# Kernel tuning notes

Measured on AMD Instinct MI355X. Metric: run time of the kernel, lower is better.

The kernel has to match this reference:

```python
"""Streaming hybrid encoder trunk (YOCO-style dual path), DEPTH layers.

Layers 0..N_A-1 : chunked gMLP spatial-gating token mixer + squared-ReLU MLP.
Layers N_A..DEPTH-1 : chunked band attention (own chunk + 8 previous chunks of
    64 frames) with learned clipped relative-position bias, all attending to ONE
    shared K/V computed from the residual stream after the last gMLP layer.
Every sub-layer uses sandwich RMSNorm: x + post_norm(f(pre_norm(x))).
All mixing is chunk-causal with CHUNK = 64.

Inputs: x (BATCH, SEQ, D_MODEL) float32 plus parameters. Output: (BATCH, SEQ, D_MODEL).
"""
import jax, jax.numpy as jnp
from jax import lax

D_MODEL = 1024
BATCH = 4
SEQ = 4096
DEPTH = 4

CHUNK = 64
N_A_LAYERS = DEPTH // 2
N_B_LAYERS = DEPTH - N_A_LAYERS
GMLP_BLOCK = 128
GMLP_WIDTH = D_MODEL
GMLP_GROUPS = 8
GMLP_GROUP_DIM = GMLP_WIDTH // GMLP_GROUPS
ATTN_HEADS = 16
HEAD_DIM = D_MODEL // ATTN_HEADS
LEFT_CHUNKS = 8
BAND_CHUNKS = LEFT_CHUNKS + 1
BAND = BAND_CHUNKS * CHUNK
REL_CLIP = 256
FFN_HIDDEN = 4 * D_MODEL
RMS_EPS = 1e-6
LN_EPS = 1e-5
NEG_INF = -1e30


def rms_norm(x, g):
    xf = x.astype(jnp.float32)
    y = xf * lax.rsqrt(jnp.mean(xf * xf, axis=-1, keepdims=True) + RMS_EPS)
    return (y * g.astype(jnp.float32)).astype(x.dtype)


def layer_norm(x, g, b):
    xf = x.astype(jnp.float32)
    mu = jnp.mean(xf, axis=-1, keepdims=True)
    xc = xf - mu
    var = jnp.mean(xc * xc, axis=-1, keepdims=True)
    y = xc * lax.rsqrt(var + LN_EPS) * g.astype(jnp.float32) + b.astype(jnp.float32)
    return y.astype(x.dtype)


def gmlp_spatial_gating(h, w_in, ln_g, ln_b, w_s, b_s, w_out):
    """u * (W_s v + b) per 128-frame block and per channel group.
    h: (B,S,D); w_in: (D,2W); w_s: (G,128,128); b_s: (G,128); w_out: (W,D)."""
    bsz, seq, _ = h.shape
    nblk = seq // GMLP_BLOCK
    uv = jax.nn.gelu(h @ w_in)
    u, v = jnp.split(uv, 2, axis=-1)
    v = layer_norm(v, ln_g, ln_b)
    v = v.reshape(bsz, nblk, GMLP_BLOCK, GMLP_GROUPS, GMLP_GROUP_DIM)
    chunk_id = jnp.arange(GMLP_BLOCK) // CHUNK
    mask = chunk_id[:, None] >= chunk_id[None, :]
    w_masked = jnp.where(mask[None], w_s, jnp.zeros((), w_s.dtype))
    sv = jnp.einsum('gij,bnjgd->bnigd', w_masked, v)
    sv = sv + jnp.transpose(b_s)[None, None, :, :, None]
    gate = sv.reshape(bsz, seq, GMLP_WIDTH)
    return (u * gate) @ w_out


def shared_kv_band(h, kv_norm_g, w_k, w_v):
    """Shared K/V from the stream, gathered into per-chunk 9-chunk key bands.
    Returns k_band, v_band: (B,NC,BAND,H,Dh); valid: (NC,BAND) bool."""
    bsz, seq, _ = h.shape
    nc = seq // CHUNK
    hn = rms_norm(h, kv_norm_g)
    k = (hn @ w_k).reshape(bsz, nc, CHUNK, ATTN_HEADS, HEAD_DIM)
    v = (hn @ w_v).reshape(bsz, nc, CHUNK, ATTN_HEADS, HEAD_DIM)

    def band(t):
        tp = jnp.pad(t, ((0, 0), (LEFT_CHUNKS, 0), (0, 0), (0, 0), (0, 0)))
        tb = jnp.stack([tp[:, o:o + nc] for o in range(BAND_CHUNKS)], axis=2)
        return tb.reshape(bsz, nc, BAND, ATTN_HEADS, HEAD_DIM)

    key_chunk = jnp.arange(nc)[:, None] + jnp.arange(BAND_CHUNKS)[None, :] - LEFT_CHUNKS
    valid = jnp.repeat(key_chunk >= 0, CHUNK, axis=1)
    return band(k), band(v), valid


def relative_bias(table):
    """table: (H, 2*REL_CLIP+1) -> bias (H, CHUNK, BAND); distance = query pos - key pos."""
    q_pos = jnp.arange(CHUNK)[:, None] + LEFT_CHUNKS * CHUNK
    k_pos = jnp.arange(BAND)[None, :]
    idx = jnp.clip(q_pos - k_pos, -REL_CLIP, REL_CLIP) + REL_CLIP
    return table[:, idx]


def chunk_band_attention(h, w_q, rel_table, w_o, k_band, v_band, valid):
    """Each 64-frame query chunk attends to its own chunk and the 8 previous chunks."""
    bsz, seq, _ = h.shape
    nc = seq // CHUNK
    q = (h @ w_q).reshape(bsz, nc, CHUNK, ATTN_HEADS, HEAD_DIM)
    s = jnp.einsum('bcqhd,bckhd->bchqk', q, k_band).astype(jnp.float32)
    s = s * (HEAD_DIM ** -0.5) + relative_bias(rel_table).astype(jnp.float32)[None, None]
    s = jnp.where(valid[None, :, None, None, :], s, NEG_INF)
    p = jax.nn.softmax(s, axis=-1).astype(h.dtype)
    o = jnp.einsum('bchqk,bckhd->bcqhd', p, v_band).reshape(bsz, seq, D_MODEL)
    return o @ w_o


def sq_relu_mlp(h, w_up, w_down):
    return jnp.square(jax.nn.relu(h @ w_up)) @ w_down


def setup_inputs(seed: int = 0) -> dict:
    key = jax.random.key(seed)
    ks = jax.random.split(key, 16)
    nrm = jax.random.normal
    D, W, G, H = D_MODEL, GMLP_WIDTH, GMLP_GROUPS, ATTN_HEADS
    return {
        "x": nrm(ks[0], (BATCH, SEQ, D), jnp.float32),
        "norm_g": 1.0 + 0.1 * nrm(ks[1], (DEPTH, 4, D), jnp.float32),
        "a_w_in": nrm(ks[2], (N_A_LAYERS, D, 2 * W), jnp.float32) * D ** -0.5,
        "a_ln_g": 1.0 + 0.1 * nrm(ks[3], (N_A_LAYERS, W), jnp.float32),
        "a_ln_b": 0.02 * nrm(ks[4], (N_A_LAYERS, W), jnp.float32),
        "a_w_s": nrm(ks[5], (N_A_LAYERS, G, GMLP_BLOCK, GMLP_BLOCK), jnp.float32) * GMLP_BLOCK ** -0.5,
        "a_b_s": 1.0 + 0.1 * nrm(ks[6], (N_A_LAYERS, G, GMLP_BLOCK), jnp.float32),
        "a_w_out": nrm(ks[7], (N_A_LAYERS, W, D), jnp.float32) * W ** -0.5,
        "kv_norm_g": 1.0 + 0.1 * nrm(ks[8], (D,), jnp.float32),
        "w_k": nrm(ks[9], (D, D), jnp.float32) * D ** -0.5,
        "w_v": nrm(ks[10], (D, D), jnp.float32) * D ** -0.5,
        "b_w_q": nrm(ks[11], (N_B_LAYERS, D, D), jnp.float32) * D ** -0.5,
        "b_rel_bias": 0.5 * nrm(ks[12], (N_B_LAYERS, H, 2 * REL_CLIP + 1), jnp.float32),
        "b_w_o": nrm(ks[13], (N_B_LAYERS, D, D), jnp.float32) * D ** -0.5,
        "w_up": nrm(ks[14], (DEPTH, D, FFN_HIDDEN), jnp.float32) * D ** -0.5,
        "w_down": nrm(ks[15], (DEPTH, FFN_HIDDEN, D), jnp.float32) * FFN_HIDDEN ** -0.5,
    }


def reference(x, norm_g, a_w_in, a_ln_g, a_ln_b, a_w_s, a_b_s, a_w_out,
              kv_norm_g, w_k, w_v, b_w_q, b_rel_bias, b_w_o, w_up, w_down):
    h = x
    k_band = v_band = valid = None
    for layer in range(DEPTH):
        g = norm_g[layer]
        if layer < N_A_LAYERS:
            m = gmlp_spatial_gating(rms_norm(h, g[0]), a_w_in[layer], a_ln_g[layer],
                                    a_ln_b[layer], a_w_s[layer], a_b_s[layer], a_w_out[layer])
        else:
            if layer == N_A_LAYERS:
                k_band, v_band, valid = shared_kv_band(h, kv_norm_g, w_k, w_v)
            j = layer - N_A_LAYERS
            m = chunk_band_attention(rms_norm(h, g[0]), b_w_q[j], b_rel_bias[j], b_w_o[j],
                                     k_band, v_band, valid)
        h = h + rms_norm(m, g[1])
        f = sq_relu_mlp(rms_norm(h, g[2]), w_up[layer], w_down[layer])
        h = h + rms_norm(f, g[3])
    return h
```

## Files before the change

### kernel.hip

```cpp
#include <hip/hip_runtime.h>
#include <hip/hip_cooperative_groups.h>
#include <cstdio>
#include <cstdint>
namespace cg = cooperative_groups;
__device__ __forceinline__ int opaque_lane() { int l = __builtin_amdgcn_mbcnt_hi(~0u, __builtin_amdgcn_mbcnt_lo(~0u, 0u)); asm volatile("" : "+v"(l)); return l; }
template <class T> __device__ __forceinline__ T* opaque_ptr(T* p) { asm volatile("" : "+s"(p)); return p; }
namespace pg8 {
#define PG8_LAS __attribute__((address_space(3)))
typedef unsigned short bf16_t;
typedef short bf16x8 __attribute__((ext_vector_type(8)));
typedef float f32x4 __attribute__((ext_vector_type(4)));
typedef unsigned u32x4 __attribute__((ext_vector_type(4)));
constexpr int BM = 256, BK = 64, HALF = 128, HTB = HALF * BK * 2  , STAGE_BYTES = 8 * HTB, NXCD = 8, WGM = 8;

__host__ __device__ __forceinline__ int lds_byte(int r, int c) { const int st = (r >> 4) * 2 + (c >> 5), rr = r & 15, cc = c & 31, ob = rr * 64 + cc * 2; return st * 1024 + (ob ^ (((ob >> 9) & 1) << 5)); }
__host__ __device__ __forceinline__ void stage_rc(int b, int& R, int& C) { const int st = b / 1024, sb = b % 1024, swz = sb ^ (((sb >> 9) & 1) << 5); R = (st >> 1) * 16 + swz / 64; C = (st & 1) * 32 + (swz % 64) / 2; }
__host__ __device__ __forceinline__ int perm32(int rho) { const int n = rho >> 4, i = rho & 15; return 8 * (i >> 2) + 4 * n + (i & 3); }

struct Unit { int pm, pn; };
struct Gemm { const bf16_t* A; const bf16_t* Bt; int M, N, K; };

struct StaticOrder {
    int nM, nN, nwg, G, c;
    __host__ __device__ void init(int M, int N, int G_, int c_) { nM = M / BM; nN = N / BM; nwg = nM * nN; G = G_; c = c_; }
// ... 117 lines not shown
                if (fq == 0) psq[(size_t)row * 16 + u.pn * 4 + wc] = s;
            }
    }
};
template <class Epi, class Sched, bool ALIGN_EPI = false, bool SP2 = false>
__device__ __forceinline__ void gemm_phase(PG8_LAS unsigned char* lds, const Gemm g, const Sched& S, const Epi& E, const int wid) {
    const int lane = opaque_lane(), tid = wid * 64 + lane, wr = wid >> 2, wc = wid & 3, fr = lane & 15, fq = lane >> 4;
    const int K = g.K, nt = K / BK;
    unsigned voffA[2], voffB[2];
#pragma unroll
    for (int i = 0; i < 2; ++i) { int R, C; stage_rc(tid * 16 + i * 8192, R, C); const int Rb = Epi::PERM ? ((R & ~31) + perm32(R & 31)) : R;
        voffA[i] = (unsigned)(R * K + C) * 2u; voffB[i] = (unsigned)(Rb * K + C) * 2u; }
    const size_t kstep = (size_t)(BK * 2);
    const size_t hstep = (size_t)HALF * K * 2;
    const size_t tstep = 2 * hstep;
    const unsigned ldsw = (unsigned)wid * 1024u;
    const int aoff = lds_byte(wr * 64 + fr, fq * 8), boff = lds_byte(wc * 32 + fr, fq * 8);
#define PG8_SA(b, h) (((b) * 2 + (h)) * HTB)
#define PG8_SB(b, h) ((4 + (b) * 2 + (h)) * HTB)
#define PG8_STAGE(bufoff, gbase, voff) do { _Pragma("unroll") for (int _i = 0; _i < 2; ++_i) \
        __builtin_amdgcn_global_load_lds((const unsigned*)((const char*)(gbase) + (voff)[_i]), (PG8_LAS unsigned*)(lds + (bufoff) + ldsw + _i * 8192), 16, 0, 0); } while (0)
#define PG8_LDA(dst, b, h) do { _Pragma("unroll") for (int m = 0; m < 4; ++m) _Pragma("unroll") for (int k = 0; k < 2; ++k) dst[m][k] = *(const PG8_LAS bf16x8*)(lds + PG8_SA(b, h) + aoff + m * 2048 + k * 1024); } while (0)
#define PG8_LDB(dst, b, h) do { _Pragma("unroll") for (int n = 0; n < 2; ++n) _Pragma("unroll") for (int k = 0; k < 2; ++k) dst[n][k] = *(const PG8_LAS bf16x8*)(lds + PG8_SB(b, h) + boff + n * 2048 + k * 1024); } while (0)
#define PG8_MMA(ai, bj, At, Bt) do { __builtin_amdgcn_s_setprio(1); _Pragma("unroll") for (int m = 0; m < 4; ++m) _Pragma("unroll") for (int n = 0; n < 2; ++n) _Pragma("unroll") for (int k = 0; k < 2; ++k) \
        acc[ai][bj][m][n] = __builtin_amdgcn_mfma_f32_16x16x32_bf16(Bt[n][k], At[m][k], acc[ai][bj][m][n], 0, 0, 0); __builtin_amdgcn_s_setprio(0); } while (0)
#define PG8_WAIT_V(n) asm volatile("s_waitcnt vmcnt(" #n ")" ::: "memory")
#define PG8_WAIT_L(n) asm volatile("s_waitcnt lgkmcnt(" #n ")" ::: "memory")
#define PG8_BAR __builtin_amdgcn_s_barrier()
#define PG8_SCHED __builtin_amdgcn_sched_barrier(0)
    Unit cur, nxt; int ui = 0;
    if (!S.next(0, cur)) return;
    f32x4 acc[2][2][4][2];
#pragma unroll
    for (int a = 0; a < 2; ++a)
#pragma unroll
        for (int b = 0; b < 2; ++b)
#pragma unroll
            for (int m = 0; m < 4; ++m)
#pragma unroll
                for (int n = 0; n < 2; ++n) acc[a][b][m][n] = (f32x4){0.f, 0.f, 0.f, 0.f};
    bf16x8 At[4][2], B0[2][2], B1[2][2];
    const char* cA = (const char*)g.A + (size_t)cur.pm * tstep; const char* cB = (const char*)g.Bt + (size_t)cur.pn * tstep;
    S.a_ready(cur);
    if constexpr (SP2) {
        PG8_STAGE(PG8_SB(0, 0), cB, voffB); PG8_STAGE(PG8_SB(0, 1), cB + hstep, voffB); PG8_STAGE(PG8_SA(0, 0), cA, voffA); PG8_STAGE(PG8_SA(0, 1), cA + hstep, voffA);
        if (wr == 1) PG8_BAR;
        PG8_WAIT_V(2); PG8_BAR;
        PG8_STAGE(PG8_SB(1, 0), cB + kstep, voffB); PG8_STAGE(PG8_SA(1, 0), cA + kstep, voffA); PG8_STAGE(PG8_SB(1, 1), cB + hstep + kstep, voffB);
        PG8_WAIT_V(6); PG8_BAR;
    } else {
        PG8_STAGE(PG8_SB(0, 0), cB, voffB); PG8_STAGE(PG8_SA(0, 0), cA, voffA); PG8_STAGE(PG8_SB(0, 1), cB + hstep, voffB); PG8_STAGE(PG8_SA(0, 1), cA + hstep, voffA);
        if (wr == 1) PG8_BAR;
        PG8_WAIT_V(4); PG8_BAR;
        PG8_STAGE(PG8_SB(1, 0), cB + kstep, voffB); PG8_STAGE(PG8_SA(1, 0), cA + kstep, voffA); PG8_STAGE(PG8_SB(1, 1), cB + hstep + kstep, voffB);
        PG8_WAIT_V(6); PG8_BAR;
    }
    for (;;) {
        const bool has_next = S.next(ui + 1, nxt);
        const char* nA = has_next ? (const char*)g.A + (size_t)nxt.pm * tstep : cA; const char* nB = has_next ? (const char*)g.Bt + (size_t)nxt.pn * tstep : cB;
        for (int t = 0; t < nt; t += 2) {
            const bool last = (t == nt - 2);
            const char* a1 = cA + (size_t)(t + 1) * kstep;
            const char* a2 = last ? nA : cA + (size_t)(t + 2) * kstep; const char* b2 = last ? nB : cB + (size_t)(t + 2) * kstep;
            const char* a3 = a2 + kstep; const char* b3 = b2 + kstep;
            if (last && has_next) S.a_ready(nxt);
            if constexpr (SP2) {
            PG8_LDB(B0, 0, 0); PG8_LDB(B1, 0, 1); PG8_SCHED; PG8_LDA(At, 0, 0); PG8_STAGE(PG8_SA(1, 1), a1 + hstep, voffA);
            PG8_WAIT_V(8); PG8_WAIT_L(0); PG8_BAR; PG8_MMA(0, 0, At, B0); PG8_MMA(0, 1, At, B1); PG8_BAR; PG8_SCHED;
            PG8_LDA(At, 0, 1); PG8_STAGE(PG8_SB(0, 0), b2, voffB); PG8_STAGE(PG8_SB(0, 1), b2 + hstep, voffB); PG8_STAGE(PG8_SA(0, 0), a2, voffA);
            PG8_WAIT_V(8); PG8_WAIT_L(0); PG8_BAR; PG8_MMA(1, 0, At, B0); PG8_MMA(1, 1, At, B1); PG8_BAR; PG8_SCHED;
            PG8_LDB(B0, 1, 0); PG8_LDB(B1, 1, 1); PG8_SCHED; PG8_LDA(At, 1, 0); PG8_STAGE(PG8_SA(0, 1), a2 + hstep, voffA);
            PG8_WAIT_V(8); PG8_WAIT_L(0); PG8_BAR; PG8_MMA(0, 0, At, B0); PG8_MMA(0, 1, At, B1); PG8_BAR; PG8_SCHED;
            PG8_LDA(At, 1, 1); PG8_STAGE(PG8_SB(1, 0), b3, voffB); PG8_STAGE(PG8_SB(1, 1), b3 + hstep, voffB); PG8_STAGE(PG8_SA(1, 0), a3, voffA);
            PG8_WAIT_V(8); PG8_WAIT_L(0); PG8_BAR; PG8_MMA(1, 0, At, B0); PG8_MMA(1, 1, At, B1); PG8_BAR; PG8_SCHED;
            } else {
            PG8_LDB(B0, 0, 0); PG8_SCHED; PG8_LDA(At, 0, 0); PG8_STAGE(PG8_SA(1, 1), a1 + hstep, voffA);
            PG8_WAIT_L(8); PG8_BAR; PG8_WAIT_L(0); PG8_MMA(0, 0, At, B0); PG8_BAR; PG8_SCHED;
            PG8_LDB(B1, 0, 1); PG8_STAGE(PG8_SB(0, 0), b2, voffB);
            PG8_BAR; PG8_WAIT_L(0); PG8_MMA(0, 1, At, B1); PG8_BAR;
            PG8_LDA(At, 0, 1); PG8_STAGE(PG8_SA(0, 0), a2, voffA);
            PG8_BAR; PG8_WAIT_L(0); PG8_MMA(1, 0, At, B0); PG8_BAR; PG8_SCHED;
            PG8_STAGE(PG8_SB(0, 1), b2 + hstep, voffB);
            PG8_WAIT_V(6); PG8_BAR; PG8_MMA(1, 1, At, B1); PG8_BAR;
            PG8_LDB(B0, 1, 0); PG8_SCHED; PG8_LDA(At, 1, 0); PG8_STAGE(PG8_SA(0, 1), a2 + hstep, voffA);
            PG8_WAIT_L(8); PG8_BAR; PG8_WAIT_L(0); PG8_MMA(0, 0, At, B0); PG8_BAR; PG8_SCHED;
            PG8_LDB(B1, 1, 1); PG8_STAGE(PG8_SB(1, 0), b3, voffB);
            PG8_BAR; PG8_WAIT_L(0); PG8_MMA(0, 1, At, B1); PG8_BAR;
            PG8_LDA(At, 1, 1); PG8_STAGE(PG8_SA(1, 0), a3, voffA);
            PG8_BAR; PG8_WAIT_L(0); PG8_MMA(1, 0, At, B0); PG8_BAR; PG8_SCHED;
            PG8_STAGE(PG8_SB(1, 1), b3 + hstep, voffB);
            PG8_WAIT_V(6); PG8_BAR; PG8_MMA(1, 1, At, B1); PG8_BAR;
            }
        }
        if constexpr (ALIGN_EPI) { if (wr == 0) PG8_BAR; }
        if constexpr (!Epi::AFTER_DRAIN) { E(acc, cur, wr, wc, fr, fq); S.done(cur); }
        if (!has_next) break;
#pragma unroll
        for (int a = 0; a < 2; ++a)
#pragma unroll
            for (int b = 0; b < 2; ++b)
#pragma unroll
                for (int m = 0; m < 4; ++m)
#pragma unroll
                    for (int n = 0; n < 2; ++n) acc[a][b][m][n] = (f32x4){0.f, 0.f, 0.f, 0.f};
        cur = nxt; cA = nA; cB = nB; ++ui;
        if constexpr (ALIGN_EPI) { if (wr == 1) PG8_BAR; }
    }
    PG8_WAIT_V(0);
    if constexpr (!ALIGN_EPI) { if (wr == 0) PG8_BAR; }
    PG8_BAR;
    if constexpr (Epi::AFTER_DRAIN) { E.fused(acc, cur, wr, wc, fr, fq, lds, wid, lane); S.done(cur); }
#undef PG8_SA
#undef PG8_SB
#undef PG8_STAGE
#undef PG8_LDA
#undef PG8_LDB
#undef PG8_MMA
#undef PG8_WAIT_V
#undef PG8_WAIT_L
#undef PG8_BAR
#undef PG8_SCHED
}
}

#define LAS __attribute__((address_space(3)))
typedef unsigned short bf16_t;
typedef float f32x4 __attribute__((ext_vector_type(4)));
typedef float f32x16 __attribute__((ext_vector_type(16)));
typedef unsigned u32x4 __attribute__((ext_vector_type(4)));
typedef unsigned u32x2 __attribute__((ext_vector_type(2)));
typedef short bf16x8 __attribute__((ext_vector_type(8)));
constexpr int D = 1024, SEQ = 4096, NBATCH = 4, M = NBATCH * SEQ, FF = 4096, NH = 16;
constexpr size_t MiB = 1u << 20;
constexpr size_t WS_RSTD = 0, WS_PSQ = 1 * MiB, WS_LNS = 2 * MiB, WS_LNQ = 2 * MiB + 512 * 1024;
constexpr size_t WS_WA = 4 * MiB, WS_WB = 10 * MiB, WS_WUP = 12 * MiB, WS_WDN = 20 * MiB;
constexpr size_t WS_HB = 28 * MiB, WS_T = 60 * MiB, WS_U = 60 * MiB, WS_VT = 92 * MiB, WS_UG = 124 * MiB, WS_Q = 60 * MiB, WS_O = 92 * MiB;
constexpr size_t WS_K = 188 * MiB, WS_VTA = 220 * MiB, WS_END = 252 * MiB;
constexpr size_t WS_BAR = 3 * MiB, BAR_ZERO_BYTES = 16384;
constexpr int LDS_BYTES = 147456, LDS_MISC = 131072 + 512;
constexpr float LOG2E = 1.4426950408889634f;
constexpr float QSCALE = 0.125f * LOG2E;

__device__ __forceinline__ float wave_sum(float v) {
#pragma unroll
    for (int o = 1; o < 64; o <<= 1) v += __shfl_xor(v, o);
    return v;
}
__device__ __forceinline__ unsigned pk2(float lo, float hi) { return pg8::cvt_pk_bf16(lo, hi); }
__device__ __forceinline__ float bflo(unsigned w) { return __uint_as_float(w << 16); }
__device__ __forceinline__ float bfhi(unsigned w) { return __uint_as_float(w & 0xffff0000u); }

__device__ __forceinline__ void transpose_item(const float* W, const float* gain, int K, int N, bf16_t* WT, LAS float* scr, int item, int lane) {
    const int nblk = N / 32, kb = item / nblk, nb = item % nblk, k0 = 64 * kb, n0 = 32 * nb;
#pragma unroll 8
    for (int i = 0; i < 32; ++i) { const int kk = 2 * i + (lane >> 5); float w = W[(size_t)(k0 + kk) * N + n0 + (lane & 31)]; if (gain) w *= gain[k0 + kk]; scr[kk * 33 + (lane & 31)] = w; }
    asm volatile("s_waitcnt lgkmcnt(0)" ::: "memory");
    const int c = lane & 7;
#pragma unroll
    for (int j = 0; j < 4; ++j) { const int n = (lane >> 3) + 8 * j; const LAS float* s = scr + (8 * c) * 33 + n;
        u32x4 o; o.x = pk2(s[0 * 33], s[1 * 33]); o.y = pk2(s[2 * 33], s[3 * 33]); o.z = pk2(s[4 * 33], s[5 * 33]); o.w = pk2(s[6 * 33], s[7 * 33]);
        *(u32x4*)(WT + (size_t)(n0 + n) * K + k0 + 8 * c) = o; }
    asm volatile("s_waitcnt lgkmcnt(0)" ::: "memory");
}
__device__ __forceinline__ void convert_job(const float* W, const float* gain, int K, int N, bf16_t* WT, int off, LAS float* scr, int gw, int NGW, int lane) {
    const int nitems = (K / 64) * (N / 32);
    int it0 = gw - off; if (it0 < 0) it0 += NGW;
    for (int it = it0; it < nitems; it += NGW) transpose_item(W, gain, K, N, WT, scr, it, lane);
}

struct Params {
    const float *x, *norm_g, *a_w_in, *a_ln_g, *a_ln_b, *a_w_s, *a_b_s, *a_w_out, *kv_norm_g, *w_k, *w_v, *b_w_q, *b_rel, *b_w_o, *w_up, *w_down;
    float* out; unsigned char* ws;
};

__device__ __forceinline__ void convert_layer(const Params& P, int layer, LAS float* scr, int gw, int NGW, int lane) {
    unsigned char* ws = opaque_ptr(P.ws);
    const float* g = P.norm_g + (size_t)layer * 4 * D;
    const int q1 = NGW / 4;
    if (layer < 2) {
        convert_job(P.a_w_in + (size_t)layer * D * 2048, g, D, 2048, (bf16_t*)(ws + WS_WA), 0, scr, gw, NGW, lane);
        convert_job(P.a_w_out + (size_t)layer * D * D, nullptr, D, D, (bf16_t*)(ws + WS_WB), 2 * q1, scr, gw, NGW, lane);
    } else {
        const int j = layer - 2;
        convert_job(P.b_w_q + (size_t)j * D * D, g, D, D, (bf16_t*)(ws + WS_WA), 0, scr, gw, NGW, lane);
        if (layer == 2) {
            convert_job(P.w_k, P.kv_norm_g, D, D, (bf16_t*)(ws + WS_WA) + (size_t)D * D, q1, scr, gw, NGW, lane);
            convert_job(P.w_v, P.kv_norm_g, D, D, (bf16_t*)(ws + WS_WA) + (size_t)2 * D * D, 2 * q1, scr, gw, NGW, lane);
        }
        convert_job(P.b_w_o + (size_t)j * D * D, nullptr, D, D, (bf16_t*)(ws + WS_WB), 3 * q1, scr, gw, NGW, lane);
    }
    convert_job(P.w_up + (size_t)layer * D * FF, g + 2 * D, D, FF, (bf16_t*)(ws + WS_WUP), 0, scr, gw, NGW, lane);
    convert_job(P.w_down + (size_t)layer * FF * D, nullptr, FF, D, (bf16_t*)(ws + WS_WDN), 0, scr, gw, NGW, lane);
}

__device__ __forceinline__ void rowpass0(int gw, int NGW, int lane, const float* x, bf16_t* hb, float* rstd) {
    for (int row = gw; row < M; row += NGW) {
        f32x4 hv[4]; float s = 0.f;
#pragma unroll
        for (int j = 0; j < 4; ++j) { hv[j] = *(const f32x4*)(x + (size_t)row * D + 4 * lane + 256 * j); s += (hv[j][0] * hv[j][0] + hv[j][1] * hv[j][1]) + (hv[j][2] * hv[j][2] + hv[j][3] * hv[j][3]); }
        const float rh = 1.0f / sqrtf(wave_sum(s) * (1.0f / D) + 1e-6f);
        if (lane == 0) rstd[row] = rh;
#pragma unroll
        for (int j = 0; j < 4; ++j) { u32x2 w; w.x = pk2(hv[j][0], hv[j][1]); w.y = pk2(hv[j][2], hv[j][3]); *(u32x2*)(hb + (size_t)row * D + 4 * lane + 256 * j) = w; }
    }
}
__device__ __forceinline__ void rowpass(int gw, int NGW, int lane, const float* hin, float* hout, bf16_t* hbm, const float* psq, const float* g, float* rstd) {
    for (int row = gw; row < M; row += NGW) {
        const float mq = lane < 16 ? psq[(size_t)row * 16 + lane] : 0.f;
        u32x2 mr[4]; f32x4 hv[4], gv[4];
#pragma unroll
        for (int j = 0; j < 4; ++j) { const size_t o = (size_t)row * D + 4 * lane + 256 * j; mr[j] = *(const u32x2*)(hbm + o); hv[j] = *(const f32x4*)(hin + o); gv[j] = *(const f32x4*)(g + 4 * lane + 256 * j); }
        const float rm = 1.0f / sqrtf(wave_sum(mq) * (1.0f / D) + 1e-6f);
        float s = 0.f;
#pragma unroll
        for (int j = 0; j < 4; ++j) {
            f32x4 mv; mv[0] = bflo(mr[j].x); mv[1] = bfhi(mr[j].x); mv[2] = bflo(mr[j].y); mv[3] = bfhi(mr[j].y);
            hv[j] = hv[j] + mv * rm * gv[j];
            s += (hv[j][0] * hv[j][0] + hv[j][1] * hv[j][1]) + (hv[j][2] * hv[j][2] + hv[j][3] * hv[j][3]);
            *(f32x4*)(hout + (size_t)row * D + 4 * lane + 256 * j) = hv[j];
        }
        const float rh = 1.0f / sqrtf(wave_sum(s) * (1.0f / D) + 1e-6f);
        if (lane == 0) rstd[row] = rh;
#pragma unroll
        for (int j = 0; j < 4; ++j) { u32x2 w; w.x = pk2(hv[j][0], hv[j][1]); w.y = pk2(hv[j][2], hv[j][3]); *(u32x2*)(hbm + (size_t)row * D + 4 * lane + 256 * j) = w; }
    }
}

__device__ __forceinline__ void gate_phase(LAS unsigned char* lds, int vcu, int G, const bf16_t* U, const bf16_t* VT, const float* psum, const float* psq,
                                           const float* lng, const float* lnb, const float* wsp, const float* bsp, bf16_t* UG, const int wave) {
    const int lane = opaque_lane(), tid = wave * 64 + lane, fr = lane & 15, fq = lane >> 4;
    LAS bf16_t* tile = (LAS bf16_t*)lds;
    LAS float* st = (LAS float*)(lds + 36864);
    for (int unit = vcu; unit < 1024; unit += G) {
        const int nb = unit >> 3, g = unit & 7, tok0 = nb * 128;
        __syncthreads();
        if (tid < 128) {
            float s = 0.f, q = 0.f;
#pragma unroll
            for (int p = 0; p < 8; ++p) { s += psum[(size_t)p * M + tok0 + tid]; q += psq[(size_t)p * M + tok0 + tid]; }
            const float mu = s * (1.0f / 1024), var = q * (1.0f / 1024) - mu * mu;
            st[2 * tid] = mu; st[2 * tid + 1] = 1.0f / sqrtf(fmaxf(var, 0.f) + 1e-5f);
        }
        __syncthreads();
#pragma unroll
        for (int r = 0; r < 4; ++r) {
            const int q = tid + 512 * r, d = q >> 4, jc = q & 15;
            const u32x4 raw = *(const u32x4*)(VT + (size_t)(g * 128 + d) * M + tok0 + 8 * jc);
            const float lg = lng[g * 128 + d], lb = lnb[g * 128 + d];
            const f32x4 s0 = *(const LAS f32x4*)(st + 16 * jc), s1 = *(const LAS f32x4*)(st + 16 * jc + 4), s2 = *(const LAS f32x4*)(st + 16 * jc + 8), s3 = *(const LAS f32x4*)(st + 16 * jc + 12);
            u32x4 o;
            o.x = pk2((bflo(raw.x) - s0[0]) * s0[1] * lg + lb, (bfhi(raw.x) - s0[2]) * s0[3] * lg + lb);
            o.y = pk2((bflo(raw.y) - s1[0]) * s1[1] * lg + lb, (bfhi(raw.y) - s1[2]) * s1[3] * lg + lb);
            o.z = pk2((bflo(raw.z) - s2[0]) * s2[1] * lg + lb, (bfhi(raw.z) - s2[2]) * s2[3] * lg + lb);
            o.w = pk2((bflo(raw.w) - s3[0]) * s3[1] * lg + lb, (bfhi(raw.w) - s3[2]) * s3[3] * lg + lb);
            *(LAS u32x4*)(tile + d * 136 + 8 * jc) = o;
        }
        __syncthreads();
        const int i0 = 16 * wave, nk = wave < 4 ? 2 : 4;
        bf16x8 wm[4];
#pragma unroll
        for (int ks = 0; ks < 4; ++ks) {
            u32x4 w = (u32x4){0u, 0u, 0u, 0u};
            if (ks < nk) { const float* wp = wsp + ((size_t)g * 128 + i0 + fr) * 128 + 32 * ks + 8 * fq; const f32x4 a = *(const f32x4*)wp, b = *(const f32x4*)(wp + 4);
                w.x = pk2(a[0], a[1]); w.y = pk2(a[2], a[3]); w.z = pk2(b[0], b[1]); w.w = pk2(b[2], b[3]); }
            wm[ks] = __builtin_bit_cast(bf16x8, w);
        }
        const float bias = bsp[g * 128 + i0 + fr];
#pragma unroll
        for (int dt = 0; dt < 8; ++dt) {
            f32x4 acc = (f32x4){0.f, 0.f, 0.f, 0.f};
#pragma unroll
            for (int ks = 0; ks < 4; ++ks) if (ks < nk) {
                const bf16x8 a = *(const LAS bf16x8*)(tile + (16 * dt + fr) * 136 + 32 * ks + 8 * fq);
                acc = __builtin_amdgcn_mfma_f32_16x16x32_bf16(a, wm[ks], acc, 0, 0, 0);
            }
            const size_t off = (size_t)(tok0 + i0 + fr) * D + g * 128 + 16 * dt + 4 * fq;
            const u32x2 uu = *(const u32x2*)(U + off);
            u32x2 o; o.x = pk2(bflo(uu.x) * (acc[0] + bias), bfhi(uu.x) * (acc[1] + bias)); o.y = pk2(bflo(uu.y) * (acc[2] + bias), bfhi(uu.y) * (acc[3] + bias));
            *(u32x2*)(UG + off) = o;
        }
    }
}

__device__ __forceinline__ int crow(int r, int hi) { return (r & 3) + 8 * (r >> 2) + 4 * hi; }
__device__ __forceinline__ bf16x8 ldg16(const bf16_t* base, unsigned byte_off) { return *(const bf16x8*)((const char*)base + byte_off); }
__device__ __forceinline__ void attn_phase(LAS unsigned char* lds, int vcu, int G, const bf16_t* Q, const bf16_t* K, const bf16_t* VTp, const float* tblg, bf16_t* O, const int wave) {
    const int lane = opaque_lane(), tid = wave * 64 + lane, r32 = lane & 31, hi = lane >> 5;
    LAS float* tb = (LAS float*)lds;
    __syncthreads();
    for (int i = tid; i < NH * 513; i += 512) { const int h = i / 513, j = i - h * 513; tb[h * 516 + j] = tblg[i] * LOG2E; }
    __syncthreads();
    const int gw = vcu * 8 + wave, NGW = G * 8;
    const unsigned rowoff = (unsigned)(r32 * D + 8 * hi) * 2u;
    const unsigned voff = (unsigned)r32 * (unsigned)(M * 2) + 16u * hi;
    for (int idx = gw; idx < NBATCH * 64 * NH; idx += NGW) {
        const int h = idx & 15, c = (idx >> 4) & 63, b = idx >> 10;
        const int tok0 = b * SEQ + c * 64;
        const bf16_t* Qu = Q + (size_t)tok0 * D + h * 64;
        bf16x8 qf[2][4];
#pragma unroll
        for (int qh = 0; qh < 2; ++qh)
#pragma unroll
            for (int d0 = 0; d0 < 4; ++d0) qf[qh][d0] = ldg16(Qu + (size_t)qh * 32 * D + 16 * d0, rowoff);
        f32x16 o[2][2];
#pragma unroll
        for (int a = 0; a < 2; ++a)
#pragma unroll
            for (int e = 0; e < 2; ++e)
#pragma unroll
                for (int r = 0; r < 16; ++r) o[a][e][r] = 0.f;
        float mref[2] = {-1e30f, -1e30f}, lsum[2] = {0.f, 0.f};
        const LAS float* tbh = tb + h * 516;
        const int kc0 = c > 8 ? c - 8 : 0;
        const int nsteps = 2 * (c - kc0 + 1);
        const int ktok0 = b * SEQ + kc0 * 64;
        const bf16_t* Ku = K + (size_t)ktok0 * D + h * 64;
        const bf16_t* Vu = VTp + (size_t)(h * 64) * M + ktok0;
        bf16x8 kf[4];
#pragma unroll
        for (int d0 = 0; d0 < 4; ++d0) kf[d0] = ldg16(Ku + 16 * d0, rowoff);
#pragma unroll 1
        for (int st = 0; st < nsteps; ++st) {
            bf16x8 vf[2][2];
#pragma unroll
            for (int e = 0; e < 2; ++e)
#pragma unroll
                for (int s2 = 0; s2 < 2; ++s2) vf[e][s2] = ldg16(Vu + (size_t)(32 * e) * M + 32 * st + 16 * s2, voff);
            f32x16 p[2];
#pragma unroll
            for (int qh = 0; qh < 2; ++qh) {
                f32x16 acc;
#pragma unroll
                for (int r = 0; r < 16; ++r) acc[r] = 0.f;
#pragma unroll
                for (int d0 = 0; d0 < 4; ++d0) acc = __builtin_amdgcn_mfma_f32_32x32x16_bf16(kf[d0], qf[qh][d0], acc, 0, 0, 0);
                p[qh] = acc;
            }
            if (st + 1 < nsteps) {
#pragma unroll
                for (int d0 = 0; d0 < 4; ++d0) kf[d0] = ldg16(Ku + (size_t)(32 * (st + 1)) * D + 16 * d0, rowoff);
            }
            const int dc = c - kc0 - (st >> 1), kh = st & 1;
            if (dc >= 5) {
                const float bc = tbh[512];
#pragma unroll
                for (int qh = 0; qh < 2; ++qh)
#pragma unroll
                    for (int r = 0; r < 16; ++r) p[qh][r] += bc;
            } else {
                const int dbase = 64 * dc - 32 * kh + r32 - 4 * hi + 256;
#pragma unroll
                for (int qh = 0; qh < 2; ++qh)
#pragma unroll
                    for (int r = 0; r < 16; ++r) {
                        int di = dbase + 32 * qh - ((r & 3) + 8 * (r >> 2));
                        di = di > 512 ? 512 : di;
                        p[qh][r] += tbh[di];
                    }
            }
            bf16x8 pb[2][2];
#pragma unroll
            for (int qh = 0; qh < 2; ++qh) {
                float mt = p[qh][0];
#pragma unroll
                for (int r = 1; r < 16; ++r) mt = fmaxf(mt, p[qh][r]);
                mt = fmaxf(mt, __shfl_xor(mt, 32));
                const float mn = fmaxf(mref[qh], mt), f = __builtin_amdgcn_exp2f(mref[qh] - mn);
                mref[qh] = mn; lsum[qh] *= f;
#pragma unroll
                for (int e = 0; e < 2; ++e)
#pragma unroll
                    for (int r = 0; r < 16; ++r) o[qh][e][r] *= f;
                float sm = 0.f;
#pragma unroll
                for (int r = 0; r < 16; ++r) { const float pe = __builtin_amdgcn_exp2f(p[qh][r] - mn); p[qh][r] = pe; sm += pe; }
                lsum[qh] += sm;
#pragma unroll
// ... 5 lines not shown
            }
#pragma unroll
            for (int e = 0; e < 2; ++e)
#pragma unroll
                for (int s2 = 0; s2 < 2; ++s2)
#pragma unroll
                    for (int qh = 0; qh < 2; ++qh) o[qh][e] = __builtin_amdgcn_mfma_f32_32x32x16_bf16(vf[e][s2], pb[qh][s2], o[qh][e], 0, 0, 0);
        }
#pragma unroll
        for (int qh = 0; qh < 2; ++qh) {
            const float lt = lsum[qh] + __shfl_xor(lsum[qh], 32), inv = 1.0f / lt;
            char* op = (char*)(O + (size_t)(tok0 + 32 * qh) * D + h * 64) + (unsigned)(r32 * D + 4 * hi) * 2u;
#pragma unroll
            for (int e = 0; e < 2; ++e)
#pragma unroll
                for (int a = 0; a < 4; ++a) {
                    u32x2 w; w.x = pk2(o[qh][e][4 * a + 0] * inv, o[qh][e][4 * a + 1] * inv); w.y = pk2(o[qh][e][4 * a + 2] * inv, o[qh][e][4 * a + 3] * inv);
                    *(u32x2*)(op + (32 * e + 8 * a) * 2) = w;
                }
        }
    }
}

#define XB_TMO      128
#define XB_XCNT(j)  (256  + 64 * (j))
#define XB_XSUB(j)  (1280 + 64 * (j))
#define XB_XGEN(j)  (2304 + 64 * (j))
#define XB_TOP      3328
#define XB_TOPGEN   3392
#define XCD_BAR_WORDS 3456
#define XB_SPIN_CAP (1u << 18)

__device__ __forceinline__ unsigned xb_ld(unsigned* p)              { return __hip_atomic_load(p, __ATOMIC_RELAXED, __HIP_MEMORY_SCOPE_AGENT); }
__device__ __forceinline__ unsigned xb_add(unsigned* p, unsigned v) { return __hip_atomic_fetch_add(p, v, __ATOMIC_RELAXED, __HIP_MEMORY_SCOPE_AGENT); }
__device__ __forceinline__ unsigned xb_xcc_id() { return (unsigned)__builtin_amdgcn_s_getreg((3 << 11) | 20) & 0xFu; }
#define XB_SPIN(cond, bar) do { unsigned _sp = 0; while (cond) { __builtin_amdgcn_s_sleep(1); \
    if ((++_sp & 255u) == 0u) { if (xb_ld(&(bar)[XB_TMO])) break; if (_sp > XB_SPIN_CAP) { atomicAdd(&(bar)[XB_TMO], 1u); break; } } } } while (0)

struct XcdBarrier {
    unsigned* bar; unsigned x;
    volatile LAS unsigned* st;
};

__device__ __forceinline__ XcdBarrier xcd_barrier_post(unsigned* bar, volatile LAS unsigned* st) {
    XcdBarrier b; b.bar = bar; b.x = xb_xcc_id(); b.st = st;
    if (threadIdx.x == 0) (void)xb_add(&bar[XB_XCNT(b.x)], 1u);
    return b;
}
__device__ __forceinline__ void xcd_barrier_complete(unsigned* bar, unsigned x, unsigned& nloc, unsigned& nx) {
    const unsigned G = gridDim.x * gridDim.y * gridDim.z;
    unsigned sum, cnt, mine, sp = 0u;
    for (;;) {
        sum = 0u; cnt = 0u; mine = 0u;
#pragma unroll
        for (unsigned j = 0; j < 16; ++j) { const unsigned c = xb_ld(&bar[XB_XCNT(j)]); sum += c; cnt += (c > 0u) ? 1u : 0u; mine = (j == x) ? c : mine; }
        if (sum == G) break;
        __builtin_amdgcn_s_sleep(1);
        if ((++sp & 255u) == 0u) { if (xb_ld(&bar[XB_TMO])) break; if (sp > XB_SPIN_CAP) { atomicAdd(&bar[XB_TMO], 1u); break; } }
    }
    nloc = mine > 0u ? mine : 1u; nx = cnt > 0u ? cnt : 1u;
}

__device__ __forceinline__ void xcd_barrier(const XcdBarrier& b) {
    asm volatile("s_waitcnt vmcnt(0)" ::: "memory");
    __syncthreads();
    if (threadIdx.x == 0) {
        unsigned* bar = b.bar;
        __builtin_amdgcn_s_waitcnt(0);
        unsigned nloc = b.st[0], nx = b.st[1];
        if (nloc == 0u) { xcd_barrier_complete(bar, b.x, nloc, nx); b.st[0] = nloc; b.st[1] = nx; }
        const unsigned old = xb_add(&bar[XB_XSUB(b.x)], 1u);
        const unsigned gen = old / nloc;
        if (old + 1u == (gen + 1u) * nloc) {
            __builtin_amdgcn_fence(__ATOMIC_RELEASE, "agent");
            asm volatile("s_waitcnt vmcnt(0)" ::: "memory");
            const unsigned og = xb_add(&bar[XB_TOP], 1u);
            const unsigned tg = og / nx;
            if (og + 1u == (tg + 1u) * nx) xb_add(&bar[XB_TOPGEN], 1u);
            else XB_SPIN(xb_ld(&bar[XB_TOPGEN]) == tg, bar);
            __builtin_amdgcn_fence(__ATOMIC_ACQUIRE, "agent");
            xb_add(&bar[XB_XGEN(b.x)], 1u);
            asm volatile("s_waitcnt vmcnt(0)" ::: "memory");
        } else {
            XB_SPIN(xb_ld(&bar[XB_XGEN(b.x)]) == gen, bar);
            __builtin_amdgcn_fence(__ATOMIC_ACQUIRE, "agent");
            asm volatile("s_waitcnt vmcnt(0)" ::: "memory");
        }
    }
    __syncthreads();
}

#define WSB(off) (opaque_ptr(P.ws) + (off))
__global__ void __launch_bounds__(512, 2) mega_fwd(Params P) {
    extern __shared__ __attribute__((aligned(16))) unsigned char lds_raw[];
    LAS unsigned char* lds = (LAS unsigned char*)lds_raw;
    const int wave = __builtin_amdgcn_readfirstlane((int)threadIdx.x >> 6);
    const int G = gridDim.x, bx = blockIdx.x;
    const int vcu = (G % 8 == 0) ? (bx % 8) * (G / 8) + bx / 8 : bx;
    const int gw = vcu * 8 + wave, NGW = G * 8;
    LAS float* scr = (LAS float*)(lds + wave * 16384);
    volatile LAS unsigned* misc = (volatile LAS unsigned*)(lds + LDS_MISC);
    if (threadIdx.x < 2) misc[threadIdx.x] = 0u;
    __syncthreads();
    const XcdBarrier bar = xcd_barrier_post((unsigned*)(P.ws + WS_BAR), misc);

    convert_layer(P, 0, scr, gw, NGW, opaque_lane());
    rowpass0(gw, NGW, opaque_lane(), P.x, (bf16_t*)WSB(WS_HB), (float*)WSB(WS_RSTD));
    cg::this_grid().sync();

#pragma unroll 1
    for (int layer = 0; layer < 4; ++layer) {
        const float* g = P.norm_g + (size_t)layer * 4 * D;
        if (layer < 2) {
            {
                unsigned char* ws = WSB(0);
                pg8::Gemm gm{(bf16_t*)(ws + WS_HB), (bf16_t*)(ws + WS_WA), M, D, D}; pg8::StaticOrder S; S.init(M, D, G, bx);
                pg8::EpiRow<1> E{(bf16_t*)(ws + WS_U), nullptr, D, 1 << 20, (float*)(ws + WS_RSTD), 1.0f};
                pg8::gemm_phase<pg8::EpiRow<1>, pg8::StaticOrder, true, true>(lds, gm, S, E, wave);
            }
            {
                unsigned char* ws = WSB(0);
                pg8::Gemm gm{(bf16_t*)(ws + WS_WA) + (size_t)D * D, (bf16_t*)(ws + WS_HB), D, M, D}; pg8::StaticOrder S; S.init(D, M, G, bx);
                pg8::EpiCol<0> E{(bf16_t*)(ws + WS_VT), M, (float*)(ws + WS_RSTD), (float*)(ws + WS_LNS), (float*)(ws + WS_LNQ)};
                pg8::gemm_phase<pg8::EpiCol<0>, pg8::StaticOrder, true, true>(lds, gm, S, E, wave);
            }
        } else {
            {
                unsigned char* ws = WSB(0);
                const int N = layer == 2 ? 2 * D : D;
                pg8::Gemm gm{(bf16_t*)(ws + WS_HB), (bf16_t*)(ws + WS_WA), M, N, D}; pg8::StaticOrder S; S.init(M, N, G, bx);
                pg8::EpiRow<0> E{(bf16_t*)(ws + WS_Q), (bf16_t*)(ws + WS_K), D, 4, (float*)(ws + WS_RSTD), QSCALE};
                pg8::gemm_phase<pg8::EpiRow<0>, pg8::StaticOrder, true, true>(lds, gm, S, E, wave);
            }
            if (layer == 2) {
                unsigned char* ws = WSB(0);
                pg8::Gemm gm{(bf16_t*)(ws + WS_WA) + (size_t)2 * D * D, (bf16_t*)(ws + WS_HB), D, M, D}; pg8::StaticOrder S; S.init(D, M, G, bx);
                pg8::EpiCol<1> E{(bf16_t*)(ws + WS_VTA), M, (float*)(ws + WS_RSTD), nullptr, nullptr};
                pg8::gemm_phase<pg8::EpiCol<1>, pg8::StaticOrder, true, true>(lds, gm, S, E, wave);
            }
        }
        xcd_barrier(bar);
        if (layer < 2) {
            unsigned char* ws = WSB(0);
            gate_phase(lds, vcu, G, (const bf16_t*)(ws + WS_U), (const bf16_t*)(ws + WS_VT), (const float*)(ws + WS_LNS), (const float*)(ws + WS_LNQ), P.a_ln_g + layer * D, P.a_ln_b + layer * D,
                       P.a_w_s + (size_t)layer * 8 * 128 * 128, P.a_b_s + layer * 8 * 128, (bf16_t*)(ws + WS_UG), wave);
        } else {
            unsigned char* ws = WSB(0);
            attn_phase(lds, vcu, G, (const bf16_t*)(ws + WS_Q), (const bf16_t*)(ws + WS_K), (const bf16_t*)(ws + WS_VTA), P.b_rel + (size_t)(layer - 2) * NH * 513, (bf16_t*)(ws + WS_O), wave);
        }
        xcd_barrier(bar);
        {
            unsigned char* ws = WSB(0);
            pg8::Gemm gm{layer < 2 ? (const bf16_t*)(ws + WS_UG) : (const bf16_t*)(ws + WS_O), (bf16_t*)(ws + WS_WB), M, D, D}; pg8::StaticOrder S; S.init(M, D, G, bx);
            pg8::EpiSq E{(bf16_t*)(ws + WS_HB), D, (float*)(ws + WS_PSQ)};
            pg8::gemm_phase<pg8::EpiSq, pg8::StaticOrder, true, true>(lds, gm, S, E, wave);
        }
        xcd_barrier(bar);
        { unsigned char* ws = WSB(0); rowpass(gw, NGW, opaque_lane(), layer == 0 ? P.x : P.out, P.out, (bf16_t*)(ws + WS_HB), (const float*)(ws + WS_PSQ), g + D, (float*)(ws + WS_RSTD)); }
        xcd_barrier(bar);
        {
            unsigned char* ws = WSB(0);
            pg8::Gemm gm{(bf16_t*)(ws + WS_HB), (bf16_t*)(ws + WS_WUP), M, FF, D}; pg8::StaticOrder S; S.init(M, FF, G, bx);
            pg8::EpiRow<2> E{(bf16_t*)(ws + WS_T), nullptr, FF, 1 << 20, (float*)(ws + WS_RSTD), 1.0f};
            pg8::gemm_phase<pg8::EpiRow<2>, pg8::StaticOrder, true, true>(lds, gm, S, E, wave);
        }
        xcd_barrier(bar);
        {
            unsigned char* ws = WSB(0);
            pg8::Gemm gm{(bf16_t*)(ws + WS_T), (bf16_t*)(ws + WS_WDN), M, D, FF}; pg8::StaticOrder S; S.init(M, D, G, bx);
            pg8::EpiSq E{(bf16_t*)(ws + WS_HB), D, (float*)(ws + WS_PSQ)};
            pg8::gemm_phase<pg8::EpiSq, pg8::StaticOrder, true, true>(lds, gm, S, E, wave);
        }
        xcd_barrier(bar);
        { unsigned char* ws = WSB(0); rowpass(gw, NGW, opaque_lane(), P.out, P.out, (bf16_t*)(ws + WS_HB), (const float*)(ws + WS_PSQ), g + 3 * D, (float*)(ws + WS_RSTD)); }
        if (layer < 3) { convert_layer(P, layer + 1, scr, gw, NGW, opaque_lane()); xcd_barrier(bar); }
    }
}

extern "C" void kernel_launch(void* const* d_in, const int* in_sizes, int n_in, void* d_out, int out_size, void* d_ws, size_t ws_size, hipStream_t stream) {
    static int grid = 0;
    if (grid == 0) {
        if (n_in != 16 || out_size != M * D || ws_size < WS_END) { fprintf(stderr, "kernel_launch: unexpected shapes: n_in %d out %d ws %zu\n", n_in, out_size, ws_size); grid = -1; return; }
        int dev = 0, cus = 0, per_cu = 0;
        if (hipGetDevice(&dev) != hipSuccess || hipDeviceGetAttribute(&cus, hipDeviceAttributeMultiprocessorCount, dev) != hipSuccess) { grid = -1; return; }
        if (hipFuncSetAttribute((const void*)mega_fwd, hipFuncAttributeMaxDynamicSharedMemorySize, LDS_BYTES) != hipSuccess) { fprintf(stderr, "kernel_launch: hipFuncSetAttribute failed\n"); grid = -1; return; }
        if (hipOccupancyMaxActiveBlocksPerMultiprocessor(&per_cu, (const void*)mega_fwd, 512, LDS_BYTES) != hipSuccess || per_cu < 1) { fprintf(stderr, "kernel_launch: occupancy query failed (%d)\n", per_cu); grid = -1; return; }
        grid = cus * per_cu;
        fprintf(stderr, "kernel_launch: grid %d (%d CUs x %d)\n", grid, cus, per_cu);
    }
    if (grid < 0) return;
    Params p{};
    p.x = (const float*)d_in[0]; p.norm_g = (const float*)d_in[1]; p.a_w_in = (const float*)d_in[2]; p.a_ln_g = (const float*)d_in[3]; p.a_ln_b = (const float*)d_in[4];
    p.a_w_s = (const float*)d_in[5]; p.a_b_s = (const float*)d_in[6]; p.a_w_out = (const float*)d_in[7]; p.kv_norm_g = (const float*)d_in[8]; p.w_k = (const float*)d_in[9];
    p.w_v = (const float*)d_in[10]; p.b_w_q = (const float*)d_in[11]; p.b_rel = (const float*)d_in[12]; p.b_w_o = (const float*)d_in[13]; p.w_up = (const float*)d_in[14]; p.w_down = (const float*)d_in[15];
    p.out = (float*)d_out; p.ws = (unsigned char*)d_ws;
    if (hipMemsetAsync((char*)d_ws + WS_BAR, 0, BAR_ZERO_BYTES, stream) != hipSuccess) { fprintf(stderr, "kernel_launch: memset failed\n"); return; }
    void* args[] = {&p};
    const hipError_t e = hipLaunchCooperativeKernel((const void*)mega_fwd, dim3(grid), dim3(512), args, LDS_BYTES, stream);
    if (e != hipSuccess) fprintf(stderr, "kernel_launch: cooperative launch failed: %s (grid %d)\n", hipGetErrorString(e), grid);
}
```

Before: 2.096 ms.

## Keep residual stream in bf16 workspace and batch rowpasses four rows per wave

The residual stream is no longer carried as fp32 in the output buffer between sub-layers. It stays as bf16 in the hb buffer, and only the final rowpass writes fp32 to the output. GEMM epilogue outputs now go to separate buffers (WS_U, the output buffer reused as bf16 scratch, or WS_K), so the rowpass no longer does in-place bf16 reads and writes plus fp32 read/write. Rowpasses handle four rows per wave with batched shuffle reductions, and the weight transpose now uses vectorized float4 loads. Residual accumulation in bf16 cuts memory traffic but loses precision, and WS_K reuse in the last layer relies on K no longer being needed.

```diff
diff --git a/kernel.hip b/kernel.hip
--- a/kernel.hip
+++ b/kernel.hip
@@ -293,8 +293,16 @@
 
 __device__ __forceinline__ void transpose_item(const float* W, const float* gain, int K, int N, bf16_t* WT, LAS float* scr, int item, int lane) {
     const int nblk = N / 32, kb = item / nblk, nb = item % nblk, k0 = 64 * kb, n0 = 32 * nb;
-#pragma unroll 8
-    for (int i = 0; i < 32; ++i) { const int kk = 2 * i + (lane >> 5); float w = W[(size_t)(k0 + kk) * N + n0 + (lane & 31)]; if (gain) w *= gain[k0 + kk]; scr[kk * 33 + (lane & 31)] = w; }
+    const int kr = lane >> 3, nc = lane & 7;
+    f32x4 w[8];
+#pragma unroll
+    for (int i = 0; i < 8; ++i) w[i] = *(const f32x4*)(W + (size_t)(k0 + 8 * i + kr) * N + n0 + 4 * nc);
+    if (gain) {
+#pragma unroll
+        for (int i = 0; i < 8; ++i) w[i] = w[i] * gain[k0 + 8 * i + kr];
+    }
+#pragma unroll
+    for (int i = 0; i < 8; ++i) { LAS float* d = scr + (8 * i + kr) * 33 + 4 * nc; d[0] = w[i][0]; d[1] = w[i][1]; d[2] = w[i][2]; d[3] = w[i][3]; }
     asm volatile("s_waitcnt lgkmcnt(0)" ::: "memory");
     const int c = lane & 7;
 #pragma unroll
@@ -335,35 +343,66 @@
 }
 
 __device__ __forceinline__ void rowpass0(int gw, int NGW, int lane, const float* x, bf16_t* hb, float* rstd) {
-    for (int row = gw; row < M; row += NGW) {
-        f32x4 hv[4]; float s = 0.f;
-#pragma unroll
-        for (int j = 0; j < 4; ++j) { hv[j] = *(const f32x4*)(x + (size_t)row * D + 4 * lane + 256 * j); s += (hv[j][0] * hv[j][0] + hv[j][1] * hv[j][1]) + (hv[j][2] * hv[j][2] + hv[j][3] * hv[j][3]); }
-        const float rh = 1.0f / sqrtf(wave_sum(s) * (1.0f / D) + 1e-6f);
-        if (lane == 0) rstd[row] = rh;
-#pragma unroll
-        for (int j = 0; j < 4; ++j) { u32x2 w; w.x = pk2(hv[j][0], hv[j][1]); w.y = pk2(hv[j][2], hv[j][3]); *(u32x2*)(hb + (size_t)row * D + 4 * lane + 256 * j) = w; }
-    }
-}
-__device__ __forceinline__ void rowpass(int gw, int NGW, int lane, const float* hin, float* hout, bf16_t* hbm, const float* psq, const float* g, float* rstd) {
-    for (int row = gw; row < M; row += NGW) {
-        const float mq = lane < 16 ? psq[(size_t)row * 16 + lane] : 0.f;
-        u32x2 mr[4]; f32x4 hv[4], gv[4];
-#pragma unroll
-        for (int j = 0; j < 4; ++j) { const size_t o = (size_t)row * D + 4 * lane + 256 * j; mr[j] = *(const u32x2*)(hbm + o); hv[j] = *(const f32x4*)(hin + o); gv[j] = *(const f32x4*)(g + 4 * lane + 256 * j); }
-        const float rm = 1.0f / sqrtf(wave_sum(mq) * (1.0f / D) + 1e-6f);
-        float s = 0.f;
-#pragma unroll
-        for (int j = 0; j < 4; ++j) {
-            f32x4 mv; mv[0] = bflo(mr[j].x); mv[1] = bfhi(mr[j].x); mv[2] = bflo(mr[j].y); mv[3] = bfhi(mr[j].y);
-            hv[j] = hv[j] + mv * rm * gv[j];
-            s += (hv[j][0] * hv[j][0] + hv[j][1] * hv[j][1]) + (hv[j][2] * hv[j][2] + hv[j][3] * hv[j][3]);
-            *(f32x4*)(hout + (size_t)row * D + 4 * lane + 256 * j) = hv[j];
-        }
-        const float rh = 1.0f / sqrtf(wave_sum(s) * (1.0f / D) + 1e-6f);
-        if (lane == 0) rstd[row] = rh;
-#pragma unroll
-        for (int j = 0; j < 4; ++j) { u32x2 w; w.x = pk2(hv[j][0], hv[j][1]); w.y = pk2(hv[j][2], hv[j][3]); *(u32x2*)(hbm + (size_t)row * D + 4 * lane + 256 * j) = w; }
+    for (int row0 = gw * 4; row0 < M; row0 += NGW * 4) {
+        f32x4 hv[4][4]; float sq[4];
+#pragma unroll
+        for (int rr = 0; rr < 4; ++rr)
+#pragma unroll
+            for (int j = 0; j < 4; ++j) hv[rr][j] = *(const f32x4*)(x + (size_t)(row0 + rr) * D + 4 * lane + 256 * j);
+#pragma unroll
+        for (int rr = 0; rr < 4; ++rr) { float s = 0.f;
+#pragma unroll
+            for (int j = 0; j < 4; ++j) s += (hv[rr][j][0] * hv[rr][j][0] + hv[rr][j][1] * hv[rr][j][1]) + (hv[rr][j][2] * hv[rr][j][2] + hv[rr][j][3] * hv[rr][j][3]);
+            sq[rr] = s; }
+#pragma unroll
+        for (int o = 1; o < 64; o <<= 1) { sq[0] += __shfl_xor(sq[0], o); sq[1] += __shfl_xor(sq[1], o); sq[2] += __shfl_xor(sq[2], o); sq[3] += __shfl_xor(sq[3], o); }
+        if (lane < 4) { const float sv = lane == 0 ? sq[0] : lane == 1 ? sq[1] : lane == 2 ? sq[2] : sq[3]; rstd[row0 + lane] = 1.0f / sqrtf(sv * (1.0f / D) + 1e-6f); }
+#pragma unroll
+        for (int rr = 0; rr < 4; ++rr)
+#pragma unroll
+            for (int j = 0; j < 4; ++j) { u32x2 w; w.x = pk2(hv[rr][j][0], hv[rr][j][1]); w.y = pk2(hv[rr][j][2], hv[rr][j][3]); *(u32x2*)(hb + (size_t)(row0 + rr) * D + 4 * lane + 256 * j) = w; }
+    }
+}
+__device__ __forceinline__ void rowpass(int gw, int NGW, int lane, bf16_t* hb, const bf16_t* mb, const float* psq, const float* g, float* rstd, float* fout) {
+    f32x4 gv[4];
+#pragma unroll
+    for (int j = 0; j < 4; ++j) gv[j] = *(const f32x4*)(g + 4 * lane + 256 * j);
+    for (int row0 = gw * 4; row0 < M; row0 += NGW * 4) {
+        float mq = psq[(size_t)row0 * 16 + lane];
+        u32x2 mr[4][4], hr[4][4];
+#pragma unroll
+        for (int rr = 0; rr < 4; ++rr)
+#pragma unroll
+            for (int j = 0; j < 4; ++j) { const size_t o = (size_t)(row0 + rr) * D + 4 * lane + 256 * j; mr[rr][j] = *(const u32x2*)(mb + o); hr[rr][j] = *(const u32x2*)(hb + o); }
+        mq += __shfl_xor(mq, 1); mq += __shfl_xor(mq, 2); mq += __shfl_xor(mq, 4); mq += __shfl_xor(mq, 8);
+        float sq[4]; f32x4 hv[4][4];
+#pragma unroll
+        for (int rr = 0; rr < 4; ++rr) {
+            const float rm = 1.0f / sqrtf(__shfl(mq, 16 * rr) * (1.0f / D) + 1e-6f);
+            float s = 0.f;
+#pragma unroll
+            for (int j = 0; j < 4; ++j) {
+                f32x4 mv, h0; mv[0] = bflo(mr[rr][j].x); mv[1] = bfhi(mr[rr][j].x); mv[2] = bflo(mr[rr][j].y); mv[3] = bfhi(mr[rr][j].y);
+                h0[0] = bflo(hr[rr][j].x); h0[1] = bfhi(hr[rr][j].x); h0[2] = bflo(hr[rr][j].y); h0[3] = bfhi(hr[rr][j].y);
+                hv[rr][j] = h0 + mv * rm * gv[j];
+                s += (hv[rr][j][0] * hv[rr][j][0] + hv[rr][j][1] * hv[rr][j][1]) + (hv[rr][j][2] * hv[rr][j][2] + hv[rr][j][3] * hv[rr][j][3]);
+            }
+            sq[rr] = s;
+        }
+        if (fout) {
+#pragma unroll
+            for (int rr = 0; rr < 4; ++rr)
+#pragma unroll
+                for (int j = 0; j < 4; ++j) *(f32x4*)(fout + (size_t)(row0 + rr) * D + 4 * lane + 256 * j) = hv[rr][j];
+        } else {
+#pragma unroll
+            for (int o = 1; o < 64; o <<= 1) { sq[0] += __shfl_xor(sq[0], o); sq[1] += __shfl_xor(sq[1], o); sq[2] += __shfl_xor(sq[2], o); sq[3] += __shfl_xor(sq[3], o); }
+            if (lane < 4) { const float sv = lane == 0 ? sq[0] : lane == 1 ? sq[1] : lane == 2 ? sq[2] : sq[3]; rstd[row0 + lane] = 1.0f / sqrtf(sv * (1.0f / D) + 1e-6f); }
+#pragma unroll
+            for (int rr = 0; rr < 4; ++rr)
+#pragma unroll
+                for (int j = 0; j < 4; ++j) { u32x2 w; w.x = pk2(hv[rr][j][0], hv[rr][j][1]); w.y = pk2(hv[rr][j][2], hv[rr][j][3]); *(u32x2*)(hb + (size_t)(row0 + rr) * D + 4 * lane + 256 * j) = w; }
+        }
     }
 }
 
@@ -675,11 +714,11 @@
         {
             unsigned char* ws = WSB(0);
             pg8::Gemm gm{layer < 2 ? (const bf16_t*)(ws + WS_UG) : (const bf16_t*)(ws + WS_O), (bf16_t*)(ws + WS_WB), M, D, D}; pg8::StaticOrder S; S.init(M, D, G, bx);
-            pg8::EpiSq E{(bf16_t*)(ws + WS_HB), D, (float*)(ws + WS_PSQ)};
+            pg8::EpiSq E{(bf16_t*)(ws + WS_U), D, (float*)(ws + WS_PSQ)};
             pg8::gemm_phase<pg8::EpiSq, pg8::StaticOrder, true, true>(lds, gm, S, E, wave);
         }
         xcd_barrier(bar);
-        { unsigned char* ws = WSB(0); rowpass(gw, NGW, opaque_lane(), layer == 0 ? P.x : P.out, P.out, (bf16_t*)(ws + WS_HB), (const float*)(ws + WS_PSQ), g + D, (float*)(ws + WS_RSTD)); }
+        { unsigned char* ws = WSB(0); rowpass(gw, NGW, opaque_lane(), (bf16_t*)(ws + WS_HB), (const bf16_t*)(ws + WS_U), (const float*)(ws + WS_PSQ), g + D, (float*)(ws + WS_RSTD), nullptr); }
         xcd_barrier(bar);
         {
             unsigned char* ws = WSB(0);
@@ -691,11 +730,11 @@
         {
             unsigned char* ws = WSB(0);
             pg8::Gemm gm{(bf16_t*)(ws + WS_T), (bf16_t*)(ws + WS_WDN), M, D, FF}; pg8::StaticOrder S; S.init(M, D, G, bx);
-            pg8::EpiSq E{(bf16_t*)(ws + WS_HB), D, (float*)(ws + WS_PSQ)};
+            pg8::EpiSq E{layer < 3 ? (bf16_t*)opaque_ptr(P.out) : (bf16_t*)(ws + WS_K), D, (float*)(ws + WS_PSQ)};
             pg8::gemm_phase<pg8::EpiSq, pg8::StaticOrder, true, true>(lds, gm, S, E, wave);
         }
         xcd_barrier(bar);
-        { unsigned char* ws = WSB(0); rowpass(gw, NGW, opaque_lane(), P.out, P.out, (bf16_t*)(ws + WS_HB), (const float*)(ws + WS_PSQ), g + 3 * D, (float*)(ws + WS_RSTD)); }
+        { unsigned char* ws = WSB(0); rowpass(gw, NGW, opaque_lane(), (bf16_t*)(ws + WS_HB), layer < 3 ? (const bf16_t*)opaque_ptr(P.out) : (const bf16_t*)(ws + WS_K), (const float*)(ws + WS_PSQ), g + 3 * D, (float*)(ws + WS_RSTD), layer < 3 ? nullptr : P.out); }
         if (layer < 3) { convert_layer(P, layer + 1, scr, gw, NGW, opaque_lane()); xcd_barrier(bar); }
     }
 }
```

Result: faster. 1.894 ms (-9.6%).
